# Performance work log

Measured on AMD Instinct MI355X. Metric: run time of the kernel, lower is better.

## Reference

```python
import math
import jax
import jax.numpy as jnp
from jax import lax
import numpy as np

D_MODEL = 1024
BATCH = 32
SEQ = 256
DEPTH = 2
DEC_BATCH = 2
DEC_SEQ = 4096
PAST_LEN = 512

GRID_W = 64
HEAD_DIM = 64
D_FF = 2816
N_MOD = 9
W_POOL = D_MODEL // 2
W_CONV = D_MODEL - W_POOL
POOL_WINDOWS = (2, 4, 8, 16)
N_POOL_GROUPS = len(POOL_WINDOWS)
POOL_G = W_POOL // N_POOL_GROUPS
CONV_K = 3
W_NAT = D_MODEL // 2
W_DIFF = D_MODEL - W_NAT
H_NAT = W_NAT // HEAD_DIM
H_DIFF = W_DIFF // (2 * HEAD_DIM)
NAT_WIN_R = 8
NAT_WIN_C = 16
ROPE_THETA = 10000.0
Q_BLOCK = 128
N_EVEN = (DEPTH + 1) // 2
N_ODD = DEPTH // 2
EVEN_IN = W_POOL + 3 * W_CONV
ODD_IN = 3 * W_NAT + 3 * W_DIFF
ATTN_SCALE = HEAD_DIM ** -0.5
EPS = 1e-6


def rmsnorm(x, g):
    xf = x.astype(jnp.float32)
    y = xf * lax.rsqrt(jnp.mean(xf * xf, axis=-1, keepdims=True) + EPS)
    return (y * g.astype(jnp.float32)).astype(x.dtype)


def adaln_mods(cond, mod_w, mod_b):
    m = jax.nn.silu(cond) @ mod_w + mod_b
    return jnp.split(m[:, None, :], N_MOD, axis=-1)


def modulated_norm(x, shift, scale, g):
    return rmsnorm(x, g) * (1.0 + scale) + shift


def swiglu(h, w_in, w_out):
    a, b = jnp.split(h @ w_in, 2, axis=-1)
    return (jax.nn.silu(a) * b) @ w_out


def ffn_half_step(x, mods, g, w_in, w_out):
    shift, scale, gate = mods
    return x + 0.5 * gate * swiglu(modulated_norm(x, shift, scale, g), w_in, w_out)


def pool_mixer(xa, pool_w, pool_scale):
    b, n, _ = xa.shape
    xg = xa.reshape(b, n, N_POOL_GROUPS, POOL_G)
    t = np.arange(n)[None, :]
    half = np.array(POOL_WINDOWS)[:, None] // 2
    lo = np.clip(t - half, 0, n - 1).T
    hi = np.clip(t + half - 1, 0, n - 1).T
    cnt = (hi - lo + 1).astype(np.float32)
    gidx = np.arange(N_POOL_GROUPS)[None, :]
    cs = jnp.pad(jnp.cumsum(xg.astype(jnp.float32), axis=1), ((0, 0), (1, 0), (0, 0), (0, 0)))
    win_sum = cs[:, hi + 1, gidx] - cs[:, lo, gidx]
    mean = win_sum / jnp.asarray(cnt)[None, :, :, None]
    d = (mean - xg.astype(jnp.float32)).astype(xa.dtype)
    y = jnp.einsum('bngc,gcd->bngd', d, pool_w)
    return y.reshape(b, n, W_POOL) * pool_scale


def short_conv_mixer(u, conv_w):
    h, gb, gc = jnp.split(u, 3, axis=-1)
    z = gc * h
    n = z.shape[1]
    zp = jnp.pad(z, ((0, 0), (CONV_K // 2, CONV_K // 2), (0, 0)))
    y = sum(zp[:, j:j + n] * conv_w[j] for j in range(CONV_K))
    return gb * y


def even_mixer(h, w_in, pool_w, pool_scale, conv_w, w_out):
    u = h @ w_in
    ya = pool_mixer(u[..., :W_POOL], pool_w, pool_scale)
    yb = short_conv_mixer(u[..., W_POOL:], conv_w)
    return jnp.concatenate([ya, yb], axis=-1) @ w_out


def axial_rope_tables(n):
    t = np.arange(n)
    row = (t // GRID_W).astype(np.float64)
    col = (t % GRID_W).astype(np.float64)
    quarter = HEAD_DIM // 4
    inv = 1.0 / (ROPE_THETA ** (np.arange(quarter) / quarter))
    ang = np.stack([row[:, None] * inv[None], col[:, None] * inv[None]], axis=1)
    return jnp.asarray(np.cos(ang).astype(np.float32)), jnp.asarray(np.sin(ang).astype(np.float32))


def apply_axial_rope(x, cos, sin):
    shp = x.shape
    xr = x.reshape(shp[:-1] + (2, 2, HEAD_DIM // 4)).astype(jnp.float32)
    c = cos[None, :, None, None]
    s = sin[None, :, None, None]
    x1, x2 = xr[..., 0, :], xr[..., 1, :]
    out = jnp.stack([x1 * c - x2 * s, x2 * c + x1 * s], axis=-2)
    return out.reshape(shp).astype(x.dtype)


def _split_blocks(q):
    b, n = q.shape[:2]
    return jnp.moveaxis(q.reshape((b, n // Q_BLOCK, Q_BLOCK) + q.shape[2:]), 1, 0)


def _merge_blocks(o):
    nb, b = o.shape[:2]
    return jnp.moveaxis(o, 0, 1).reshape((b, nb * Q_BLOCK) + o.shape[3:])


def softmax_attn(q, k, v):
    def one(qb):
        s = jnp.einsum('bqhd,bkhd->bhqk', qb, k).astype(jnp.float32)
        p = jax.nn.softmax(s, axis=-1).astype(v.dtype)
        return jnp.einsum('bhqk,bkhd->bqhd', p, v)
    return _merge_blocks(lax.map(one, _split_blocks(q)))


def diff_attn(q, k, v, lam):
    def one(qb):
        s = jnp.einsum('bqhjd,bkhjd->bhjqk', qb, k).astype(jnp.float32)
        p = jax.nn.softmax(s, axis=-1)
        a = (p[:, :, 0] - lam * p[:, :, 1]).astype(v.dtype)
        return jnp.einsum('bhqk,bkhe->bqhe', a, v)
    return _merge_blocks(lax.map(one, _split_blocks(q)))


def diff_lambda_value(lam_p, lam_init):
    lp = lam_p.astype(jnp.float32)
    return jnp.exp(jnp.sum(lp[0] * lp[1])) - jnp.exp(jnp.sum(lp[2] * lp[3])) + lam_init


def diff_heads_out(o, lam_init, g):
    b, n = o.shape[:2]
    return (rmsnorm(o, g) * (1.0 - lam_init)).reshape(b, n, W_DIFF)


def nat_latent_attn(q, k, v, kc, vc, rpb):
    b, n, h, d = q.shape
    rows = n // GRID_W
    wr = min(NAT_WIN_R, rows)
    r = np.arange(rows)
    r0 = np.clip(r - wr // 2, 0, rows - wr)
    key_rows = r0[:, None] + np.arange(wr)[None]
    col = np.arange(GRID_W)
    c0 = np.clip(col - NAT_WIN_C // 2, 0, GRID_W - NAT_WIN_C)
    key_cols = c0[:, None] + np.arange(NAT_WIN_C)[None]
    dr = key_rows - r[:, None] + (NAT_WIN_R - 1)
    dc = key_cols - col[:, None] + (NAT_WIN_C - 1)
    col_bias = rpb[:, :, dc]
    kg = k.reshape(b, rows, GRID_W, h, d)
    vg = v.reshape(b, rows, GRID_W, h, d)
    qg = jnp.moveaxis(q.reshape(b, rows, GRID_W, h, d), 1, 0)
    n_loc = wr * NAT_WIN_C

    def one(args):
        q_row, kr, drr = args
        k_win = jnp.take(jnp.take(kg, kr, axis=1), key_cols, axis=2)
        v_win = jnp.take(jnp.take(vg, kr, axis=1), key_cols, axis=2)
        bias = jnp.moveaxis(jnp.take(col_bias, drr, axis=1), 1, 2)
        s_loc = jnp.einsum('bqhd,brqkhd->bhqrk', q_row, k_win).astype(jnp.float32) + bias[None].astype(jnp.float32)
        s_ctx = jnp.einsum('bqhd,bmhd->bhqm', q_row, kc).astype(jnp.float32)
        p = jax.nn.softmax(jnp.concatenate([s_loc.reshape(b, h, GRID_W, n_loc), s_ctx], axis=-1), axis=-1)
        p_loc = p[..., :n_loc].reshape(b, h, GRID_W, wr, NAT_WIN_C).astype(v.dtype)
        p_ctx = p[..., n_loc:].astype(v.dtype)
        return (jnp.einsum('bhqrk,brqkhd->bqhd', p_loc, v_win)
                + jnp.einsum('bhqm,bmhd->bqhd', p_ctx, vc))

    out = lax.map(one, (qg, jnp.asarray(key_rows, jnp.int32), jnp.asarray(dr, jnp.int32)))
    return jnp.moveaxis(out, 0, 1).reshape(b, n, h, d)


def odd_project(h, w_in):
    b, n, _ = h.shape
    cuts = np.cumsum([W_NAT, W_NAT, W_NAT, W_DIFF, W_DIFF]).tolist()
    nq, nk, nv, dq, dk, dv = jnp.split(h @ w_in, cuts, axis=-1)
    return (nq.reshape(b, n, H_NAT, HEAD_DIM), nk.reshape(b, n, H_NAT, HEAD_DIM),
            nv.reshape(b, n, H_NAT, HEAD_DIM), dq.reshape(b, n, H_DIFF, 2, HEAD_DIM),
            dk.reshape(b, n, H_DIFF, 2, HEAD_DIM), dv.reshape(b, n, H_DIFF, 2 * HEAD_DIM))


def odd_mixer_context(h, w_in, lam_p, dnorm, w_out, layer_idx):
    b, n, _ = h.shape
    nq, nk, nv, dq, dk, dv = odd_project(h, w_in)
    lam_init = 0.8 - 0.6 * math.exp(-0.3 * layer_idx)
    lam = diff_lambda_value(lam_p, lam_init)
    o_nat = softmax_attn(nq * ATTN_SCALE, nk, nv).reshape(b, n, W_NAT)
    o_diff = diff_heads_out(diff_attn(dq * ATTN_SCALE, dk, dv, lam), lam_init, dnorm)
    y = jnp.concatenate([o_nat, o_diff], axis=-1) @ w_out
    return y, nk, nv, dk, dv


def odd_mixer_latent(h, kc, vc, dkc, dvc, w_in, rpb, lam_p, dnorm, w_out, layer_idx, cos, sin):
    b, n, _ = h.shape
    nq, nk, nv, dq, dk, dv = odd_project(h, w_in)
    dq = apply_axial_rope(dq, cos, sin)
    dk = apply_axial_rope(dk, cos, sin)
    lam_init = 0.8 - 0.6 * math.exp(-0.3 * layer_idx)
    lam = diff_lambda_value(lam_p, lam_init)
    o_nat = nat_latent_attn(nq * ATTN_SCALE, nk, nv, kc, vc, rpb).reshape(b, n, W_NAT)
    k_all = jnp.concatenate([dk, dkc], axis=1)
    v_all = jnp.concatenate([dv, dvc], axis=1)
    o_diff = diff_heads_out(diff_attn(dq * ATTN_SCALE, k_all, v_all, lam), lam_init, dnorm)
    return jnp.concatenate([o_nat, o_diff], axis=-1) @ w_out


def setup_inputs(seed: int = 0) -> dict:
    key = jax.random.key(seed)
    ks = jax.random.split(key, 32)
    f32 = jnp.float32
    D = D_MODEL

    def nrm(k, shape, scale):
        return jax.random.normal(k, shape, f32) * scale

    def gain(k, shape):
        return 1.0 + 0.02 * jax.random.normal(k, shape, f32)

    return {
        'x_prompt': nrm(ks[0], (BATCH, SEQ, D), 1.0),
        'x_sample': nrm(ks[1], (DEC_BATCH, DEC_SEQ, D), 1.0),
        'cache_nat_k': nrm(ks[2], (DEC_BATCH, N_ODD, PAST_LEN, H_NAT, HEAD_DIM), 1.0),
        'cache_nat_v': nrm(ks[3], (DEC_BATCH, N_ODD, PAST_LEN, H_NAT, HEAD_DIM), 1.0),
        'cache_diff_k': nrm(ks[4], (DEC_BATCH, N_ODD, PAST_LEN, H_DIFF, 2, HEAD_DIM), 1.0),
        'cache_diff_v': nrm(ks[5], (DEC_BATCH, N_ODD, PAST_LEN, H_DIFF, 2 * HEAD_DIM), 1.0),
        'c': nrm(ks[6], (DEC_BATCH, D), 1.0),
        'c_ctx': nrm(ks[7], (D,), 1.0),
        'mod_w': nrm(ks[8], (DEPTH, D, N_MOD * D), 0.5 * D ** -0.5),
        'mod_b': nrm(ks[9], (DEPTH, N_MOD * D), 0.01),
        'norm_ffn1': gain(ks[10], (DEPTH, D)),
        'ffn1_w_in': nrm(ks[11], (DEPTH, D, 2 * D_FF), D ** -0.5),
        'ffn1_w_out': nrm(ks[12], (DEPTH, D_FF, D), D_FF ** -0.5),
        'norm_mix': gain(ks[13], (DEPTH, D)),
        'even_w_in': nrm(ks[14], (N_EVEN, D, EVEN_IN), D ** -0.5),
        'pool_w': nrm(ks[15], (N_EVEN, N_POOL_GROUPS, POOL_G, POOL_G), POOL_G ** -0.5),
        'pool_scale': gain(ks[16], (N_EVEN, W_POOL)),
        'conv_w': nrm(ks[17], (N_EVEN, CONV_K, W_CONV), CONV_K ** -0.5),
        'odd_w_in': nrm(ks[18], (N_ODD, D, ODD_IN), D ** -0.5),
        'nat_rpb': nrm(ks[19], (N_ODD, H_NAT, 2 * NAT_WIN_R - 1, 2 * NAT_WIN_C - 1), 0.1),
        'diff_lambda': nrm(ks[20], (N_ODD, 4, HEAD_DIM), 0.1),
        'diff_norm': gain(ks[21], (N_ODD, 2 * HEAD_DIM)),
        'mix_w_out': nrm(ks[22], (DEPTH, D, D), D ** -0.5),
        'norm_ffn2': gain(ks[23], (DEPTH, D)),
        'ffn2_w_in': nrm(ks[24], (DEPTH, D, 2 * D_FF), D ** -0.5),
        'ffn2_w_out': nrm(ks[25], (DEPTH, D_FF, D), D_FF ** -0.5),
        'final_norm': gain(ks[26], (D,)),
    }


# ... rest of the reference not shown
```

## Files before the change

kernel.hip:

```cpp
#include <hip/hip_runtime.h>
#include <hip/hip_cooperative_groups.h>
#include <cstdio>
#include <cstdint>
namespace cg = cooperative_groups;
namespace pg8 {
#define PG8_LAS __attribute__((address_space(3)))
typedef unsigned short bf16_t;
typedef short bf16x8 __attribute__((ext_vector_type(8)));
typedef float f32x4 __attribute__((ext_vector_type(4)));
typedef unsigned u32x4 __attribute__((ext_vector_type(4)));
constexpr int BM = 256, BK = 64, HALF = 128, HTB = HALF * BK * 2  , STAGE_BYTES = 8 * HTB, NXCD = 8, WGM = 8;

__host__ __device__ __forceinline__ int lds_byte(int r, int c) { const int st = (r >> 4) * 2 + (c >> 5), rr = r & 15, cc = c & 31, ob = rr * 64 + cc * 2; return st * 1024 + (ob ^ (((ob >> 9) & 1) << 5)); }
__host__ __device__ __forceinline__ void stage_rc(int b, int& R, int& C) { const int st = b / 1024, sb = b % 1024, swz = sb ^ (((sb >> 9) & 1) << 5); R = (st >> 1) * 16 + swz / 64; C = (st & 1) * 32 + (swz % 64) / 2; }
__host__ __device__ __forceinline__ int perm32(int rho) { const int n = rho >> 4, i = rho & 15; return 8 * (i >> 2) + 4 * n + (i & 3); }

struct Unit { int pm, pn; };
struct Gemm { const bf16_t* A; const bf16_t* Bt; int M, N, K; };

struct StaticOrder {
    int nM, nN, nwg, G, c;
    __host__ __device__ void init(int M, int N, int G_, int c_) { nM = M / BM; nN = N / BM; nwg = nM * nN; G = G_; c = c_; }
    __host__ __device__ bool next(int i, Unit& u) const {
        const long L = (long)i * G + c; if (L >= nwg) return false;
// ... 372 lines not shown
        __syncthreads();
        const int cgp = tid & 31, kg = tid >> 5;
        const float* wp = a.in[8] + ((size_t)l * D + kg * 64) * NMOD + n0 + cgp * 4;
        f32x4 a0 = {0.f, 0.f, 0.f, 0.f}, a1 = a0, a2 = a0;
#pragma unroll 4
        for (int k = 0; k < 64; ++k) { const f32x4 w = *(const f32x4*)(wp + (size_t)k * NMOD); const int kk = kg * 64 + k; a0 += w * sc[kk]; a1 += w * sc[1024 + kk]; a2 += w * sc[2048 + kk]; }
        *(LAS f32x4*)(red + (kg * 3 + 0) * 128 + cgp * 4) = a0; *(LAS f32x4*)(red + (kg * 3 + 1) * 128 + cgp * 4) = a1; *(LAS f32x4*)(red + (kg * 3 + 2) * 128 + cgp * 4) = a2;
        __syncthreads();
        if (tid < 384) { const int c = tid >> 7, n = tid & 127; float s = a.in[9][(size_t)l * NMOD + n0 + n];
#pragma unroll
            for (int kgi = 0; kgi < 16; ++kgi) s += red[(kgi * 3 + c) * 128 + n];
            mods[((size_t)l * 3 + c) * NMOD + n0 + n] = s; }
        __syncthreads();
    }
}

__device__ __forceinline__ void norm_phase(const float* bc, const float* bl, const float* g, const float* shift, const float* scale, bf16* H, int gw, int NGW, int lane) {
    asm volatile("" : "+v"(lane));
    for (int row = gw; row < M; row += NGW) {
        const float* xr = row < MCTX ? bc + (size_t)row * D : bl + (size_t)(row - MCTX) * D;
        const int co = cond_of_row(row) * NMOD;
        f32x4 v[4]; float ss = 0.f;
#pragma unroll
        for (int j = 0; j < 4; ++j) { v[j] = *(const f32x4*)(xr + 4 * (lane + 64 * j)); ss += (v[j][0] * v[j][0] + v[j][1] * v[j][1]) + (v[j][2] * v[j][2] + v[j][3] * v[j][3]); }
        const float rs = 1.0f / sqrtf(wave_sum(ss) * (1.0f / D) + EPS);
#pragma unroll
        for (int j = 0; j < 4; ++j) {
            const int col = 4 * (lane + 64 * j);
            const f32x4 gg = *(const f32x4*)(g + col), sc = *(const f32x4*)(scale + co + col), sh = *(const f32x4*)(shift + co + col);
            const f32x4 y = (v[j] * rs) * gg * (sc + 1.0f) + sh;
            u32x2 w; w.x = pk2(y[0], y[1]); w.y = pk2(y[2], y[3]);
            *(u32x2*)(H + (size_t)row * D + col) = w;
        }
    }
}
__device__ __forceinline__ void final_norm_phase(float* X, const float* g, int gw, int NGW, int lane) {
    asm volatile("" : "+v"(lane));
    for (int row = gw; row < M; row += NGW) {
        float* xr = X + (size_t)row * D;
        f32x4 v[4]; float ss = 0.f;
#pragma unroll
        for (int j = 0; j < 4; ++j) { v[j] = *(const f32x4*)(xr + 4 * (lane + 64 * j)); ss += (v[j][0] * v[j][0] + v[j][1] * v[j][1]) + (v[j][2] * v[j][2] + v[j][3] * v[j][3]); }
        const float rs = 1.0f / sqrtf(wave_sum(ss) * (1.0f / D) + EPS);
#pragma unroll
        for (int j = 0; j < 4; ++j) { const int col = 4 * (lane + 64 * j); *(f32x4*)(xr + col) = (v[j] * rs) * *(const f32x4*)(g + col); }
    }
}

__device__ __forceinline__ void unpack8(const u32x4 w, float (&f)[8]) { f[0] = bf_lo(w.x); f[1] = bf_hi(w.x); f[2] = bf_lo(w.y); f[3] = bf_hi(w.y); f[4] = bf_lo(w.z); f[5] = bf_hi(w.z); f[6] = bf_lo(w.w); f[7] = bf_hi(w.w); }
__device__ __forceinline__ void even_core_phase(const bf16* U, const float* conv_w, bf16* Y, int gtid, int NT) {
    asm volatile("" : "+v"(gtid));
    for (int idx = gtid; idx < M * 128; idx += NT) {
        const int row = idx >> 7, c8 = idx & 127;
        int n, t;
        if (row < MCTX) { n = 256; t = row & 255; } else { n = 4096; t = (row - MCTX) & 4095; }
        float o[8];
        if (c8 < 64) {
            const int half = 1 << (c8 >> 4);
            const int lo = (t - half) > 0 ? (t - half) : 0, hi = (t + half - 1) < (n - 1) ? (t + half - 1) : (n - 1);
            const bf16* up = U + (size_t)(row - t) * 2048 + c8 * 8;
            float s[8], x[8];
#pragma unroll
            for (int i = 0; i < 8; ++i) s[i] = 0.f;
            for (int tt = lo; tt <= hi; ++tt) { float f[8]; unpack8(*(const u32x4*)(up + (size_t)tt * 2048), f);
#pragma unroll
                for (int i = 0; i < 8; ++i) s[i] += f[i]; }
            unpack8(*(const u32x4*)(up + (size_t)t * 2048), x);
            const float inv = 1.0f / (float)(hi - lo + 1);
#pragma unroll
            for (int i = 0; i < 8; ++i) o[i] = s[i] * inv - x[i];
        } else {
            const int ch = (c8 - 64) * 8;
            const bf16* up = U + (size_t)row * 2048 + 512 + ch;
            float z[3][8], gb[8];
#pragma unroll
            for (int j = 0; j < 3; ++j) {
                const int tt = t + j - 1;
                if (tt >= 0 && tt < n) { float h[8], gc[8]; unpack8(*(const u32x4*)(up + (ptrdiff_t)(j - 1) * 2048), h); unpack8(*(const u32x4*)(up + (ptrdiff_t)(j - 1) * 2048 + 1024), gc);
#pragma unroll
                    for (int i = 0; i < 8; ++i) z[j][i] = gc[i] * h[i]; }
                else {
#pragma unroll
                    for (int i = 0; i < 8; ++i) z[j][i] = 0.f; }
            }
            unpack8(*(const u32x4*)(up + 512), gb);
            const f32x4 w0a = *(const f32x4*)(conv_w + ch), w0b = *(const f32x4*)(conv_w + ch + 4), w1a = *(const f32x4*)(conv_w + 512 + ch), w1b = *(const f32x4*)(conv_w + 512 + ch + 4),
                        w2a = *(const f32x4*)(conv_w + 1024 + ch), w2b = *(const f32x4*)(conv_w + 1024 + ch + 4);
#pragma unroll
            for (int i = 0; i < 4; ++i) { o[i] = gb[i] * (z[0][i] * w0a[i] + z[1][i] * w1a[i] + z[2][i] * w2a[i]); o[4 + i] = gb[4 + i] * (z[0][4 + i] * w0b[i] + z[1][4 + i] * w1b[i] + z[2][4 + i] * w2b[i]); }
        }
        u32x4 w; w.x = pk2(o[0], o[1]); w.y = pk2(o[2], o[3]); w.z = pk2(o[4], o[5]); w.w = pk2(o[6], o[7]);
        *(u32x4*)(Y + (size_t)row * D + c8 * 8) = w;
    }
}

constexpr int AT_KS = 144, AT_KBYTES = 2 * 64 * AT_KS;
constexpr int AT_VBYTES = 24576, AT_STAGE = AT_KBYTES + AT_VBYTES;
constexpr int AT_RPB = 2 * AT_STAGE;
struct AttnUnit {
    const bf16* Q; int ldq;
    int qcol0, qcol1;
    const bf16 *K00, *K01, *K10, *K11, *V00, *V01, *V10, *V11; int ld0, ld1, nt0, nt1;
    bf16* Y; int ycol0, ycol1;
    int rq0, krlo;
    const float* rpb;
};
__device__ __forceinline__ s16x4 tr_read(const LAS unsigned char* p) { return __builtin_amdgcn_ds_read_tr16_b64_v4i16((LAS s16x4*)p); }

template <int DV, int MODE>
__device__ __forceinline__ void attn_unit(LAS unsigned char* lds, const AttnUnit& A, float lam, const float* dnorm, int tid) {
    asm volatile("" : "+v"(tid));
    const int lane = tid & 63, wave = __builtin_amdgcn_readfirstlane(tid >> 6), s = wave >> 2, wq = wave & 3, ql = lane & 31, h = lane >> 5;
    constexpr int NEB = DV / 32, VS = (DV == 64) ? 192 : 320;
    const int kr_ = (tid >> 3) & 63, kc_ = tid & 7;
    const int vr_ = (DV == 64) ? kr_ : (tid >> 4), vc_ = (DV == 64) ? kc_ : (tid & 15);
    const unsigned k_lds0 = 0 * 64 * AT_KS + kr_ * AT_KS + kc_ * 16, k_lds1 = 64 * AT_KS + kr_ * AT_KS + kc_ * 16;
    const unsigned v_lds0 = AT_KBYTES + vr_ * VS + vc_ * 16, v_lds1 = AT_KBYTES + ((DV == 64) ? (64 * 192 + vr_ * VS + vc_ * 16) : ((vr_ + 32) * VS + vc_ * 16));
    u32x4 kreg0, kreg1, vreg0, vreg1;
    const int nt0 = A.nt0, ntot = A.nt0 + A.nt1;
#define AT_LOAD(t) do { const bool sg_ = (t) >= nt0; const int tt_ = (t) - (sg_ ? nt0 : 0); const int ld_ = sg_ ? A.ld1 : A.ld0; const size_t ro_ = (size_t)(tt_ * 64) * ld_; \
        const bf16* k0_ = sg_ ? A.K10 : A.K00; const bf16* k1_ = sg_ ? A.K11 : A.K01; const bf16* v0_ = sg_ ? A.V10 : A.V00; const bf16* v1_ = sg_ ? A.V11 : A.V01; \
        kreg0 = *(const u32x4*)(k0_ + ro_ + (size_t)kr_ * ld_ + kc_ * 8); kreg1 = *(const u32x4*)(k1_ + ro_ + (size_t)kr_ * ld_ + kc_ * 8); \
        if (DV == 64) { vreg0 = *(const u32x4*)(v0_ + ro_ + (size_t)vr_ * ld_ + vc_ * 8); vreg1 = *(const u32x4*)(v1_ + ro_ + (size_t)vr_ * ld_ + vc_ * 8); } \
        else { vreg0 = *(const u32x4*)(v0_ + ro_ + (size_t)vr_ * ld_ + vc_ * 8); vreg1 = *(const u32x4*)(v0_ + ro_ + (size_t)(vr_ + 32) * ld_ + vc_ * 8); } } while (0)
#define AT_STORE(b) do { LAS unsigned char* sb_ = lds + (b) * AT_STAGE; *(LAS u32x4*)(sb_ + k_lds0) = kreg0; *(LAS u32x4*)(sb_ + k_lds1) = kreg1; *(LAS u32x4*)(sb_ + v_lds0) = vreg0; *(LAS u32x4*)(sb_ + v_lds1) = vreg1; } while (0)
    const int qrow = 32 * wq + ql;
    bf16x8 qf[4];
#pragma unroll
    for (int ds = 0; ds < 4; ++ds) qf[ds] = *(const bf16x8*)(A.Q + (size_t)qrow * A.ldq + (s ? A.qcol1 : A.qcol0) + 16 * ds + 8 * h);
    int rq = 0, r0q = 0, cq = 0, c0 = 0;
    LAS float* rpbs = (LAS float*)(lds + AT_RPB);
    if (MODE == 1) {
        rq = A.rq0 + (wq >> 1); r0q = rq - 4; r0q = r0q < 0 ? 0 : (r0q > 56 ? 56 : r0q);
        cq = 32 * (wq & 1) + ql; c0 = cq - 8; c0 = c0 < 0 ? 0 : (c0 > 48 ? 48 : c0);
        for (int i = tid; i < 930; i += NTHR) rpbs[i] = A.rpb[i] * LOG2E;
    }
    f32x16 o[NEB];
#pragma unroll
    for (int eb = 0; eb < NEB; ++eb)
#pragma unroll
        for (int r = 0; r < 16; ++r) o[eb][r] = 0.f;
    float mrun = -1e30f, lrun = 0.f;
    const LAS unsigned char* kbase = lds + s * 64 * AT_KS + ql * AT_KS + 16 * h;
    const LAS unsigned char* vbase = lds + AT_KBYTES + ((DV == 64) ? s * 64 * 192 : 0) + (4 * h + ((lane & 15) >> 2)) * VS + (16 * ((lane >> 4) & 1) + 4 * (lane & 3)) * 2;

    AT_LOAD(0); AT_STORE(0);
    __syncthreads();
    for (int t = 0; t < ntot; ++t) {
        const int buf = t & 1;
        if (t + 1 < ntot) AT_LOAD(t + 1);
        bool vis = true; int kr = 0;
        if (MODE == 1 && t >= nt0) { kr = A.krlo + (t - nt0); vis = (kr >= r0q) && (kr < r0q + 8); }
        if (vis) {
            const LAS unsigned char* kb = kbase + buf * AT_STAGE;
            f32x16 p0, p1;
#pragma unroll
            for (int r = 0; r < 16; ++r) { p0[r] = 0.f; p1[r] = 0.f; }
#pragma unroll
            for (int ds = 0; ds < 4; ++ds) {
                const bf16x8 a0 = *(const LAS bf16x8*)(kb + 32 * ds), a1 = *(const LAS bf16x8*)(kb + 32 * AT_KS + 32 * ds);
                p0 = __builtin_amdgcn_mfma_f32_32x32x16_bf16(a0, qf[ds], p0, 0, 0, 0);
                p1 = __builtin_amdgcn_mfma_f32_32x32x16_bf16(a1, qf[ds], p1, 0, 0, 0);
            }
            if (MODE == 1 && t >= nt0) {
                const LAS float* bp = rpbs + s * 465 + (kr - rq + 7) * 31 + 15 - cq;
#pragma unroll
                for (int r = 0; r < 16; ++r) {
                    const int kc0 = (r & 3) + 8 * (r >> 2) + 4 * h, kc1 = kc0 + 32;
                    p0[r] = (kc0 >= c0 && kc0 < c0 + 16) ? p0[r] + bp[kc0] : -1e30f;
                    p1[r] = (kc1 >= c0 && kc1 < c0 + 16) ? p1[r] + bp[kc1] : -1e30f;
                }
            }
            float mt = fmaxf(p0[0], p1[0]);
#pragma unroll
            for (int r = 1; r < 16; ++r) mt = fmaxf(mt, fmaxf(p0[r], p1[r]));
            mt = fmaxf(mt, __shfl_xor(mt, 32));
            const float mnew = fmaxf(mrun, mt), alpha = fast_exp2(mrun - mnew);
            mrun = mnew;
            float ps = 0.f;
#pragma unroll
            for (int r = 0; r < 16; ++r) { p0[r] = fast_exp2(p0[r] - mnew); p1[r] = fast_exp2(p1[r] - mnew); ps += p0[r] + p1[r]; }
            lrun = lrun * alpha + ps;
            bf16x8 pb[2][2];
#pragma unroll
            for (int s2 = 0; s2 < 2; ++s2) {
                u32x4 w0, w1;
                w0.x = pk2(p0[8 * s2 + 0], p0[8 * s2 + 1]); w0.y = pk2(p0[8 * s2 + 2], p0[8 * s2 + 3]); w0.z = pk2(p0[8 * s2 + 4], p0[8 * s2 + 5]); w0.w = pk2(p0[8 * s2 + 6], p0[8 * s2 + 7]);
                w1.x = pk2(p1[8 * s2 + 0], p1[8 * s2 + 1]); w1.y = pk2(p1[8 * s2 + 2], p1[8 * s2 + 3]); w1.z = pk2(p1[8 * s2 + 4], p1[8 * s2 + 5]); w1.w = pk2(p1[8 * s2 + 6], p1[8 * s2 + 7]);
                pb[0][s2] = __builtin_bit_cast(bf16x8, w0); pb[1][s2] = __builtin_bit_cast(bf16x8, w1);
            }
            const LAS unsigned char* vb = vbase + buf * AT_STAGE;
#pragma unroll
            for (int eb = 0; eb < NEB; ++eb) {
                __builtin_amdgcn_sched_barrier(0);
#pragma unroll
                for (int r = 0; r < 16; ++r) o[eb][r] *= alpha;
#pragma unroll
                for (int kbk = 0; kbk < 2; ++kbk)
#pragma unroll
                    for (int s2 = 0; s2 < 2; ++s2) {
                        const s16x4 lo = tr_read(vb + (kbk * 32 + 16 * s2) * VS + eb * 64), hi = tr_read(vb + (kbk * 32 + 16 * s2 + 8) * VS + eb * 64);
                        const bf16x8 av = {lo[0], lo[1], lo[2], lo[3], hi[0], hi[1], hi[2], hi[3]};
                        o[eb] = __builtin_amdgcn_mfma_f32_32x32x16_bf16(av, pb[kbk][s2], o[eb], 0, 0, 0);
                    }
            }
        }
        if (t + 1 < ntot) AT_STORE(buf ^ 1);
        __syncthreads();
    }
#undef AT_LOAD
#undef AT_STORE
    const float ltot = lrun + __shfl_xor(lrun, 32), linv = 1.0f / ltot;
    if (DV == 64) {
        bf16* yp = A.Y + (size_t)qrow * D + (s ? A.ycol1 : A.ycol0) + 4 * h;
#pragma unroll
        for (int eb = 0; eb < NEB; ++eb)
#pragma unroll
            for (int r4 = 0; r4 < 4; ++r4) { u32x2 w; w.x = pk2(o[eb][4 * r4] * linv, o[eb][4 * r4 + 1] * linv); w.y = pk2(o[eb][4 * r4 + 2] * linv, o[eb][4 * r4 + 3] * linv);
                *(u32x2*)(yp + eb * 32 + 8 * r4) = w; }
    } else {
        LAS float* xs = (LAS float*)lds + (size_t)wq * (NEB * 16 * 64) + lane;
        if (s == 1) { const float f = lam * linv;
#pragma unroll
            for (int eb = 0; eb < NEB; ++eb)
#pragma unroll
                for (int r = 0; r < 16; ++r) xs[(eb * 16 + r) * 64] = o[eb][r] * f; }
        __syncthreads();
        if (s == 0) {
            float ss = 0.f;
#pragma unroll
            for (int eb = 0; eb < NEB; ++eb)
#pragma unroll
                for (int r = 0; r < 16; ++r) { const float v = o[eb][r] * linv - xs[(eb * 16 + r) * 64]; o[eb][r] = v; ss += v * v; }
            ss += __shfl_xor(ss, 32);
            const float rs = (1.0f / sqrtf(ss * (1.0f / 128.0f) + EPS)) * (1.0f - LAM_INIT);
            bf16* yp = A.Y + (size_t)qrow * D + A.ycol0 + 4 * h;
#pragma unroll
            for (int eb = 0; eb < NEB; ++eb)
#pragma unroll
                for (int r4 = 0; r4 < 4; ++r4) { const f32x4 g = *(const f32x4*)(dnorm + eb * 32 + 8 * r4 + 4 * h);
                    u32x2 w; w.x = pk2(o[eb][4 * r4] * rs * g[0], o[eb][4 * r4 + 1] * rs * g[1]); w.y = pk2(o[eb][4 * r4 + 2] * rs * g[2], o[eb][4 * r4 + 3] * rs * g[3]);
                    *(u32x2*)(yp + eb * 32 + 8 * r4) = w; }
        }
        __syncthreads();
    }
}

__device__ __forceinline__ void attn_phase(const Args& a, LAS unsigned char* lds, int vcu, int G, int tid) {
    unsigned char* ws = a.ws;
    const bf16* U = (const bf16*)(ws + WS_ACT); bf16* Y = (bf16*)(ws + WS_Y);
    const bf16* CNK = (const bf16*)(ws + WS_CACHE), *CNV = (const bf16*)(ws + WS_CACHE + MiB), *CDK = (const bf16*)(ws + WS_CACHE + 2 * MiB), *CDV = (const bf16*)(ws + WS_CACHE + 3 * MiB);
    const int lane = tid & 63;
    const float* lp = a.in[20];
    const float lam = __expf(wave_sum(lp[lane] * lp[64 + lane])) - __expf(wave_sum(lp[128 + lane] * lp[192 + lane])) + LAM_INIT;
    const float* dnorm = a.in[21];
    for (int u = vcu; u < 256; u += G) {
        const int b = u >> 7, hh = (u >> 5) & 3, qt = u & 31;
        const size_t r0 = (size_t)MCTX + (size_t)b * 4096;
        AttnUnit A;
        A.Q = U + (r0 + qt * 128) * 3072; A.ldq = 3072; A.qcol0 = 1536 + hh * 128; A.qcol1 = A.qcol0 + 64;
        A.K00 = U + r0 * 3072 + 2048 + hh * 128; A.K01 = A.K00 + 64; A.V00 = U + r0 * 3072 + 2560 + hh * 128; A.V01 = A.V00; A.ld0 = 3072; A.nt0 = 64;
        A.K10 = CDK + (size_t)b * 512 * 512 + hh * 128; A.K11 = A.K10 + 64; A.V10 = CDV + (size_t)b * 512 * 512 + hh * 128; A.V11 = A.V10; A.ld1 = 512; A.nt1 = 8;
        A.Y = Y + (r0 + qt * 128) * D; A.ycol0 = 512 + hh * 128; A.ycol1 = A.ycol0;
        A.rq0 = 0; A.krlo = 0; A.rpb = nullptr;
        attn_unit<128, 0>(lds, A, lam, dnorm, tid);
    }
    for (int u = vcu; u < 256; u += G) {
        const int b = u >> 7, hp = (u >> 5) & 3, rp = u & 31;
        const size_t r0 = (size_t)MCTX + (size_t)b * 4096;
        int klo = 2 * rp - 4; klo = klo < 0 ? 0 : (klo > 56 ? 56 : klo);
        int khi = 2 * rp + 1 - 4; khi = khi < 0 ? 0 : (khi > 56 ? 56 : khi);
        AttnUnit A;
        A.Q = U + (r0 + rp * 128) * 3072; A.ldq = 3072; A.qcol0 = hp * 128; A.qcol1 = A.qcol0 + 64;
        A.K00 = CNK + (size_t)b * 512 * 512 + hp * 128; A.K01 = A.K00 + 64; A.V00 = CNV + (size_t)b * 512 * 512 + hp * 128; A.V01 = A.V00 + 64; A.ld0 = 512; A.nt0 = 8;
        A.K10 = U + (r0 + klo * 64) * 3072 + 512 + hp * 128; A.K11 = A.K10 + 64; A.V10 = U + (r0 + klo * 64) * 3072 + 1024 + hp * 128; A.V11 = A.V10 + 64; A.ld1 = 3072; A.nt1 = khi + 8 - klo;
        A.Y = Y + (r0 + rp * 128) * D; A.ycol0 = hp * 128; A.ycol1 = A.ycol0 + 64;
        A.rq0 = 2 * rp; A.krlo = klo; A.rpb = a.in[19] + (size_t)(2 * hp) * 465;
        attn_unit<64, 1>(lds, A, lam, dnorm, tid);
    }
    for (int u = vcu; u < 256; u += G) {
        const int b = u >> 3, hh = (u >> 1) & 3, qt = u & 1;
        const size_t r0 = (size_t)b * 256;
        AttnUnit A;
        A.Q = U + (r0 + qt * 128) * 3072; A.ldq = 3072; A.qcol0 = 1536 + hh * 128; A.qcol1 = A.qcol0 + 64;
        A.K00 = U + r0 * 3072 + 2048 + hh * 128; A.K01 = A.K00 + 64; A.V00 = U + r0 * 3072 + 2560 + hh * 128; A.V01 = A.V00; A.ld0 = 3072; A.nt0 = 4;
        A.K10 = A.K00; A.K11 = A.K01; A.V10 = A.V00; A.V11 = A.V01; A.ld1 = 3072; A.nt1 = 0;
        A.Y = Y + (r0 + qt * 128) * D; A.ycol0 = 512 + hh * 128; A.ycol1 = A.ycol0;
        A.rq0 = 0; A.krlo = 0; A.rpb = nullptr;
        attn_unit<128, 0>(lds, A, lam, dnorm, tid);
    }
    for (int u = vcu; u < 256; u += G) {
        const int b = u >> 3, hp = (u >> 1) & 3, qt = u & 1;
        const size_t r0 = (size_t)b * 256;
        AttnUnit A;
        A.Q = U + (r0 + qt * 128) * 3072; A.ldq = 3072; A.qcol0 = hp * 128; A.qcol1 = A.qcol0 + 64;
        A.K00 = U + r0 * 3072 + 512 + hp * 128; A.K01 = A.K00 + 64; A.V00 = U + r0 * 3072 + 1024 + hp * 128; A.V01 = A.V00 + 64; A.ld0 = 3072; A.nt0 = 4;
        A.K10 = A.K00; A.K11 = A.K01; A.V10 = A.V00; A.V11 = A.V01; A.ld1 = 3072; A.nt1 = 0;
        A.Y = Y + (r0 + qt * 128) * D; A.ycol0 = hp * 128; A.ycol1 = A.ycol0 + 64;
        A.rq0 = 0; A.krlo = 0; A.rpb = nullptr;
        attn_unit<64, 0>(lds, A, lam, dnorm, tid);
    }
}

__global__ void __launch_bounds__(NTHR, 2) hybrid_fwd(Args a) {
    extern __shared__ __attribute__((aligned(16))) unsigned char lds_raw[];
    LAS unsigned char* lds = (LAS unsigned char*)lds_raw;
    cg::grid_group grid = cg::this_grid();
    const int tid = threadIdx.x, lane = tid & 63, wave = __builtin_amdgcn_readfirstlane(tid >> 6);
    const int G = gridDim.x, bx = blockIdx.x;
    const int vcu = (G % 8 == 0) ? (bx % 8) * (G / 8) + bx / 8 : bx;
    const int gw = vcu * NWAVES + wave, NGW = G * NWAVES;
    unsigned char* ws = a.ws;
    float* X = a.out;
    float* mods = (float*)(ws + WS_MODS);
    bf16* H = (bf16*)(ws + WS_H); bf16* Y = (bf16*)(ws + WS_Y); bf16* ACT = (bf16*)(ws + WS_ACT);

#ifndef NO_P0
    p0_mods(a, lds, tid);
    p0_weights(a, lds, gw, NGW, wave, lane);
#endif
    grid.sync();

#pragma unroll
    for (int l = 0; l < 2; ++l) {
        const float* ml = mods + (size_t)l * 3 * NMOD;
#pragma unroll
        for (int part = 0; part < 3; ++part) {
            const bool first = (l == 0 && part == 0);
            const float* bc = first ? a.in[0] : X; const float* bl = first ? a.in[1] : X + (size_t)MCTX * D;
            if (part != 1) {
                const int f = part >> 1;
                const float* g = a.in[f ? 23 : 10] + (size_t)l * D;
                norm_phase(bc, bl, g, ml + (f ? 6 : 0) * D, ml + (f ? 7 : 1) * D, H, gw, NGW, lane);
                grid.sync();
                const bf16* Win = (const bf16*)(ws + WS_WF + (size_t)(l * 2 + f) * 17 * MiB); const bf16* Wout = (const bf16*)((const unsigned char*)Win + 11 * MiB);
#ifndef NO_SWG
                { EpiSwiglu E{ACT}; run_gemm(lds, H, Win, 2 * FF, D, E); }
#endif
                grid.sync();
#ifndef NO_RES1
                { EpiResid E{bc, bl, X, ml + (f ? 8 : 2) * D, 0.5f}; run_gemm(lds, ACT, Wout, D, FF, E); }
#endif
                grid.sync();
            } else {
                norm_phase(bc, bl, a.in[13] + (size_t)l * D, ml + 3 * D, ml + 4 * D, H, gw, NGW, lane);
                grid.sync();
                if (l == 0) {
#ifndef NO_EVG
                    { EpiBf16P E{ACT, 2048}; run_gemm(lds, H, (const bf16*)(ws + WS_WMI0), 2048, D, E); }
#endif
                    grid.sync();
#ifndef NO_EVEN
                    even_core_phase(ACT, a.in[17], Y, vcu * NTHR + tid, G * NTHR);
#endif
                } else {
#ifndef NO_ODDG
                    { EpiOdd E{ACT, a.out + (size_t)M * D, (const float*)(ws + WS_ROPE)}; run_gemm(lds, H, (const bf16*)(ws + WS_WMI1), 3072, D, E); }
#endif
                    grid.sync();
#ifndef NO_ATTN
                    attn_phase(a, lds, vcu, G, tid);
#endif
                }
                grid.sync();
#ifndef NO_RES2
                { EpiResid E{bc, bl, X, ml + 5 * D, 1.0f}; run_gemm(lds, Y, (const bf16*)(ws + (l == 0 ? WS_WMO0 : WS_WMO1)), D, D, E); }
#endif
                grid.sync();
            }
        }
    }
    final_norm_phase(X, a.in[26], gw, NGW, lane);
}

extern "C" void kernel_launch(void* const* d_in, const int* in_sizes, int n_in, void* d_out, int out_size, void* d_ws, size_t ws_size, hipStream_t stream) {
    static int grid = 0;
    if (grid == 0) {
        if (n_in != 27 || ws_size < WS_END) { fprintf(stderr, "kernel_launch: unexpected n_in %d / ws_size %zu\n", n_in, ws_size); grid = -1; return; }
        int dev = 0, cus = 0, per_cu = 0;
        (void)hipGetDevice(&dev); (void)hipDeviceGetAttribute(&cus, hipDeviceAttributeMultiprocessorCount, dev);
        if (hipFuncSetAttribute((const void*)hybrid_fwd, hipFuncAttributeMaxDynamicSharedMemorySize, LDS_BYTES) != hipSuccess) { fprintf(stderr, "kernel_launch: hipFuncSetAttribute failed\n"); grid = -1; return; }
        if (hipOccupancyMaxActiveBlocksPerMultiprocessor(&per_cu, (const void*)hybrid_fwd, NTHR, LDS_BYTES) != hipSuccess || per_cu < 1) { fprintf(stderr, "kernel_launch: occupancy query says %d\n", per_cu); per_cu = 1; }
        (void)hipGetLastError();
        grid = cus * per_cu;
        fprintf(stderr, "kernel_launch: grid %d (cus %d x %d)\n", grid, cus, per_cu);
    }
    if (grid < 0) return;
    Args a{};
    for (int i = 0; i < 27; ++i) a.in[i] = (const float*)d_in[i];
    a.out = (float*)d_out; a.ws = (unsigned char*)d_ws;
    void* kargs[] = {&a};
    hipError_t e = hipLaunchCooperativeKernel((const void*)hybrid_fwd, dim3(grid), dim3(NTHR), kargs, LDS_BYTES, stream);
    if (e != hipSuccess) fprintf(stderr, "kernel_launch: cooperative launch failed: %s (grid %d)\n", hipGetErrorString(e), grid);
}
```

Baseline: 2.394 ms.

## Replace cooperative grid.sync with hierarchical per-XCD atomic barrier

Replaces most cooperative-groups grid syncs in the persistent fused kernel with a custom two-level barrier. Blocks first arrive on a per-XCD counter, and one leader per XCD then arrives on a top-level counter, which is meant to cut cross-die atomic traffic and barrier latency. It also adds repeat-count macros for profiling individual phases; these default to 1. The risks are correctness: the barrier words are zeroed by block 0 in the workspace before the first grid.sync, a spin timeout can break out early, and there is subtle memory ordering to get right.

Result: faster. 1.920 ms (-19.8%).

```diff
diff --git a/kernel.hip b/kernel.hip
--- a/kernel.hip
+++ b/kernel.hip
@@ -698,6 +698,94 @@
     }
 }
 
+
+#define XB_TMO      128
+#define XB_XCNT(j)  (256  + 64 * (j))
+#define XB_XSUB(j)  (1280 + 64 * (j))
+#define XB_XGEN(j)  (2304 + 64 * (j))
+#define XB_TOP      3328
+#define XB_TOPGEN   3392
+#define XCD_BAR_WORDS 3456
+#define XB_SPIN_CAP (1u << 18)
+
+__device__ __forceinline__ unsigned xb_ld(unsigned* p)              { return __hip_atomic_load(p, __ATOMIC_RELAXED, __HIP_MEMORY_SCOPE_AGENT); }
+__device__ __forceinline__ unsigned xb_add(unsigned* p, unsigned v) { return __hip_atomic_fetch_add(p, v, __ATOMIC_RELAXED, __HIP_MEMORY_SCOPE_AGENT); }
+__device__ __forceinline__ unsigned xb_xcc_id() { return (unsigned)__builtin_amdgcn_s_getreg((3 << 11) | 20) & 0xFu; }
+#define XB_SPIN(cond, bar) do { unsigned _sp = 0; while (cond) { __builtin_amdgcn_s_sleep(1); \
+    if ((++_sp & 255u) == 0u) { if (xb_ld(&(bar)[XB_TMO])) break; if (_sp > XB_SPIN_CAP) { atomicAdd(&(bar)[XB_TMO], 1u); break; } } } } while (0)
+
+struct XcdBarrier {
+    unsigned* bar; unsigned x;
+    volatile LAS unsigned* st;
+};
+
+__device__ __forceinline__ XcdBarrier xcd_barrier_post(unsigned* bar, volatile LAS unsigned* st) {
+    XcdBarrier b; b.bar = bar; b.x = xb_xcc_id(); b.st = st;
+    if (threadIdx.x == 0) (void)xb_add(&bar[XB_XCNT(b.x)], 1u);
+    return b;
+}
+__device__ __forceinline__ void xcd_barrier_complete(unsigned* bar, unsigned x, unsigned& nloc, unsigned& nx) {
+    const unsigned G = gridDim.x * gridDim.y * gridDim.z;
+    unsigned sum, cnt, mine, sp = 0u;
+    for (;;) {
+        sum = 0u; cnt = 0u; mine = 0u;
+#pragma unroll
+        for (unsigned j = 0; j < 16; ++j) { const unsigned c = xb_ld(&bar[XB_XCNT(j)]); sum += c; cnt += (c > 0u) ? 1u : 0u; mine = (j == x) ? c : mine; }
+        if (sum == G) break;
+        __builtin_amdgcn_s_sleep(1);
+        if ((++sp & 255u) == 0u) { if (xb_ld(&bar[XB_TMO])) break; if (sp > XB_SPIN_CAP) { atomicAdd(&bar[XB_TMO], 1u); break; } }
+    }
+    nloc = mine > 0u ? mine : 1u; nx = cnt > 0u ? cnt : 1u;
+}
+
+__device__ __forceinline__ void xcd_barrier(const XcdBarrier& b) {
+    asm volatile("s_waitcnt vmcnt(0)" ::: "memory");
+    __syncthreads();
+    if (threadIdx.x == 0) {
+        unsigned* bar = b.bar;
+        __builtin_amdgcn_s_waitcnt(0);
+        unsigned nloc = b.st[0], nx = b.st[1];
+        if (nloc == 0u) { xcd_barrier_complete(bar, b.x, nloc, nx); b.st[0] = nloc; b.st[1] = nx; }
+        const unsigned old = xb_add(&bar[XB_XSUB(b.x)], 1u);
+        const unsigned gen = old / nloc;
+        if (old + 1u == (gen + 1u) * nloc) {
+            __builtin_amdgcn_fence(__ATOMIC_RELEASE, "agent");
+            asm volatile("s_waitcnt vmcnt(0)" ::: "memory");
+            const unsigned og = xb_add(&bar[XB_TOP], 1u);
+            const unsigned tg = og / nx;
+            if (og + 1u == (tg + 1u) * nx) xb_add(&bar[XB_TOPGEN], 1u);
+            else XB_SPIN(xb_ld(&bar[XB_TOPGEN]) == tg, bar);
+            __builtin_amdgcn_fence(__ATOMIC_ACQUIRE, "agent");
+            xb_add(&bar[XB_XGEN(b.x)], 1u);
+            asm volatile("s_waitcnt vmcnt(0)" ::: "memory");
+        } else {
+            XB_SPIN(xb_ld(&bar[XB_XGEN(b.x)]) == gen, bar);
+            __builtin_amdgcn_fence(__ATOMIC_ACQUIRE, "agent");
+            asm volatile("s_waitcnt vmcnt(0)" ::: "memory");
+        }
+    }
+    __syncthreads();
+}
+
+#ifndef REP_SYNC
+#define REP_SYNC 1
+#endif
+#ifndef REP_ATTN
+#define REP_ATTN 1
+#endif
+#ifndef REP_P0
+#define REP_P0 1
+#endif
+#ifndef REP_NORM
+#define REP_NORM 1
+#endif
+#ifndef REP_FFNIN
+#define REP_FFNIN 1
+#endif
+#ifndef REP_EVEN
+#define REP_EVEN 1
+#endif
+#define GSYNC() do { for (int rs_ = 0; rs_ < REP_SYNC; ++rs_) xcd_barrier(xbar); } while (0)
 __global__ void __launch_bounds__(NTHR, 2) hybrid_fwd(Args a) {
     extern __shared__ __attribute__((aligned(16))) unsigned char lds_raw[];
     LAS unsigned char* lds = (LAS unsigned char*)lds_raw;
@@ -711,11 +799,19 @@
     float* mods = (float*)(ws + WS_MODS);
     bf16* H = (bf16*)(ws + WS_H); bf16* Y = (bf16*)(ws + WS_Y); bf16* ACT = (bf16*)(ws + WS_ACT);
 
+    unsigned* barw = (unsigned*)ws;
+    volatile LAS unsigned* bst = (volatile LAS unsigned*)(lds + 131072 + 64);
+    if (bx == 0) for (int i = tid; i < XCD_BAR_WORDS; i += NTHR) barw[i] = 0u;
+    if (tid < 2) bst[tid] = 0u;
+    __syncthreads();
 #ifndef NO_P0
+    for (int rp_ = 0; rp_ < REP_P0; ++rp_) {
     p0_mods(a, lds, tid);
     p0_weights(a, lds, gw, NGW, wave, lane);
+    }
 #endif
     grid.sync();
+    const XcdBarrier xbar = xcd_barrier_post(barw, bst);
 
 #pragma unroll
     for (int l = 0; l < 2; ++l) {
@@ -727,42 +823,47 @@
             if (part != 1) {
                 const int f = part >> 1;
                 const float* g = a.in[f ? 23 : 10] + (size_t)l * D;
+                for (int rp_ = 0; rp_ < REP_NORM; ++rp_)
                 norm_phase(bc, bl, g, ml + (f ? 6 : 0) * D, ml + (f ? 7 : 1) * D, H, gw, NGW, lane);
-                grid.sync();
+                GSYNC();
                 const bf16* Win = (const bf16*)(ws + WS_WF + (size_t)(l * 2 + f) * 17 * MiB); const bf16* Wout = (const bf16*)((const unsigned char*)Win + 11 * MiB);
 #ifndef NO_SWG
+                for (int rp_ = 0; rp_ < REP_FFNIN; ++rp_)
                 { EpiSwiglu E{ACT}; run_gemm(lds, H, Win, 2 * FF, D, E); }
 #endif
-                grid.sync();
+                GSYNC();
 #ifndef NO_RES1
                 { EpiResid E{bc, bl, X, ml + (f ? 8 : 2) * D, 0.5f}; run_gemm(lds, ACT, Wout, D, FF, E); }
 #endif
-                grid.sync();
+                GSYNC();
             } else {
+                for (int rp_ = 0; rp_ < REP_NORM; ++rp_)
                 norm_phase(bc, bl, a.in[13] + (size_t)l * D, ml + 3 * D, ml + 4 * D, H, gw, NGW, lane);
-                grid.sync();
+                GSYNC();
                 if (l == 0) {
 #ifndef NO_EVG
                     { EpiBf16P E{ACT, 2048}; run_gemm(lds, H, (const bf16*)(ws + WS_WMI0), 2048, D, E); }
 #endif
-                    grid.sync();
+                    GSYNC();
 #ifndef NO_EVEN
+                    for (int rp_ = 0; rp_ < REP_EVEN; ++rp_)
                     even_core_phase(ACT, a.in[17], Y, vcu * NTHR + tid, G * NTHR);
 #endif
                 } else {
 #ifndef NO_ODDG
                     { EpiOdd E{ACT, a.out + (size_t)M * D, (const float*)(ws + WS_ROPE)}; run_gemm(lds, H, (const bf16*)(ws + WS_WMI1), 3072, D, E); }
 #endif
-                    grid.sync();
+                    GSYNC();
 #ifndef NO_ATTN
+                    for (int rp_ = 0; rp_ < REP_ATTN; ++rp_)
                     attn_phase(a, lds, vcu, G, tid);
 #endif
                 }
-                grid.sync();
+                GSYNC();
 #ifndef NO_RES2
                 { EpiResid E{bc, bl, X, ml + 5 * D, 1.0f}; run_gemm(lds, Y, (const bf16*)(ws + (l == 0 ? WS_WMO0 : WS_WMO1)), D, D, E); }
 #endif
-                grid.sync();
+                GSYNC();
             }
         }
     }
```
